# Performance work log

Hardware: AMD Instinct MI355X
Metric: run time of the kernel (lower is better)

Reference implementation:

```python
import jax, jax.numpy as jnp
from jax import lax
import numpy as np

D_MODEL = 2048
BATCH = 4
SEQ = 8192
DEPTH = 4
DEC_BATCH = 8
DEC_SEQ = 32
PAST_LEN = 1024

CHUNK = 64
CONV_DIM = D_MODEL // 4
CONV_WIDTH = 3
ATT_HEAD_DIM = 128
ATT_DIM = D_MODEL // 2
ATT_HEADS = ATT_DIM // ATT_HEAD_DIM
BAND_CHUNKS = 8
BAND_PAST = BAND_CHUNKS * CHUNK
BAND_LEN = BAND_PAST + CHUNK
MAX_REL = 128
ML_HEAD_DIM = 128
ML_DIM = D_MODEL // 4
ML_HEADS = ML_DIM // ML_HEAD_DIM
D_FF = 4 * D_MODEL
EPS = 1e-6
NEG_INF = -1e30
IN_SPLITS = (CONV_DIM, CONV_DIM, CONV_DIM, ATT_DIM, ATT_DIM, ATT_DIM, ML_DIM, ML_DIM, ML_DIM, ML_DIM, ML_HEADS, ML_HEADS)
IN_DIM = sum(IN_SPLITS)


def rmsnorm(x, g):
    xf = x.astype(jnp.float32)
    y = xf * lax.rsqrt(jnp.mean(xf * xf, axis=-1, keepdims=True) + EPS)
    return (y * g.astype(jnp.float32)).astype(x.dtype)


def split_proj(proj):
    idx = [int(i) for i in np.cumsum(IN_SPLITS)[:-1]]
    return jnp.split(proj, idx, axis=-1)


def short_conv(xa, gate_b, gate_c, conv_w, buf):
    u = gate_c * xa
    u_ext = jnp.concatenate([buf.astype(u.dtype), u], axis=1)
    L = u.shape[1]
    y = sum(conv_w[j] * u_ext[:, j:j + L] for j in range(CONV_WIDTH))
    return gate_b * y, u_ext[:, -(CONV_WIDTH - 1):]


def band_attention(q, k, v, q_pos, k_pos, k_valid, rel_bias):
    s = jnp.einsum('bqhd,bkhd->bhqk', q, k).astype(jnp.float32) * (ATT_HEAD_DIM ** -0.5)
    rel = jnp.clip(q_pos[:, None] - k_pos[None, :], -MAX_REL, MAX_REL) + MAX_REL
    s = s + rel_bias.astype(jnp.float32)[:, rel][None]
    s = jnp.where(k_valid[None, None, None, :], s, NEG_INF)
    p = jax.nn.softmax(s, axis=-1)
    return jnp.einsum('bhqk,bkhd->bqhd', p.astype(v.dtype), v)


def prompt_attention(q, k, v, rel_bias):
    B, L = q.shape[0], q.shape[1]
    nc = L // CHUNK
    pad = ((0, 0), (BAND_PAST, 0), (0, 0), (0, 0))
    kp = jnp.pad(k, pad)
    vp = jnp.pad(v, pad)

    def one_chunk(c):
        start = c * CHUNK
        qc = lax.dynamic_slice_in_dim(q, start, CHUNK, axis=1)
        kb = lax.dynamic_slice_in_dim(kp, start, BAND_LEN, axis=1)
        vb = lax.dynamic_slice_in_dim(vp, start, BAND_LEN, axis=1)
        q_pos = start + jnp.arange(CHUNK)
        k_pos = start - BAND_PAST + jnp.arange(BAND_LEN)
        return band_attention(qc, kb, vb, q_pos, k_pos, k_pos >= 0, rel_bias)

    out = lax.map(one_chunk, jnp.arange(nc))
    return out.transpose(1, 0, 2, 3, 4).reshape(B, L, ATT_HEADS, ATT_HEAD_DIM)


def mlstm_chunk(state, q, k, v, log_i, log_f):
    c0, n0, m0 = state
    L = q.shape[2]
    b = jnp.cumsum(log_f, axis=-1)
    causal = jnp.tril(jnp.ones((L, L), dtype=bool))
    d = jnp.where(causal, b[..., :, None] - b[..., None, :] + log_i[..., None, :], -jnp.inf)
    inter = b + m0[..., None]
    m = jnp.maximum(inter, jnp.max(d, axis=-1))
    w_intra = jnp.exp(d - m[..., None])
    w_inter = jnp.exp(inter - m)
    s = jnp.einsum('bhtd,bhsd->bhts', q, k) * w_intra
    num = w_inter[..., None] * jnp.einsum('bhtd,bhde->bhte', q, c0) + jnp.einsum('bhts,bhse->bhte', s, v)
    den = w_inter * jnp.einsum('bhtd,bhd->bht', q, n0) + jnp.sum(s, axis=-1)
    h = num / jnp.maximum(jnp.abs(den), jnp.exp(-m))[..., None]
    b_last = b[..., -1]
    g = b_last[..., None] - b + log_i
    m_new = jnp.maximum(b_last + m0, jnp.max(g, axis=-1))
    w_state = jnp.exp(g - m_new[..., None])
    decay = jnp.exp(b_last + m0 - m_new)
    kw = k * w_state[..., None]
    c_new = decay[..., None, None] * c0 + jnp.einsum('bhsd,bhse->bhde', kw, v)
    n_new = decay[..., None] * n0 + jnp.sum(kw, axis=2)
    return (c_new, n_new, m_new), h


def mlstm_prompt(q, k, v, li, lf):
    B, L = q.shape[0], q.shape[1]
    nc = L // CHUNK

    def to_chunks4(a):
        return a.reshape(B, nc, CHUNK, ML_HEADS, ML_HEAD_DIM).transpose(1, 0, 3, 2, 4)

    def to_chunks3(a):
        return a.reshape(B, nc, CHUNK, ML_HEADS).transpose(1, 0, 3, 2)

    init = (jnp.zeros((B, ML_HEADS, ML_HEAD_DIM, ML_HEAD_DIM), jnp.float32),
            jnp.zeros((B, ML_HEADS, ML_HEAD_DIM), jnp.float32),
            jnp.zeros((B, ML_HEADS), jnp.float32))

    def step(carry, xs):
        return mlstm_chunk(carry, *xs)

    xs = (to_chunks4(q), to_chunks4(k), to_chunks4(v), to_chunks3(li), to_chunks3(lf))
    final, h = lax.scan(step, init, xs)
    h = h.transpose(1, 0, 3, 2, 4).reshape(B, L, ML_HEADS, ML_HEAD_DIM)
    return h, final


def mlstm_sample(q, k, v, li, lf, state):
    st = tuple(a.astype(jnp.float32) for a in state)
    new_state, h = mlstm_chunk(st, q.transpose(0, 2, 1, 3), k.transpose(0, 2, 1, 3), v.transpose(0, 2, 1, 3),
                               li.transpose(0, 2, 1), lf.transpose(0, 2, 1))
    return h.transpose(0, 2, 1, 3), new_state


def trunk_layer(x, conv_buf, past_k, past_v, ml_state, norm_mix_g, w_in, conv_w, q_norm_g, k_norm_g, rel_bias,
                b_igate, b_fgate, mlstm_norm_g, w_out, norm_mlp_g, w_up, w_down):
    B, L, _ = x.shape
    h = rmsnorm(x, norm_mix_g)
    xa, gb, gc, q, k, v, mq, mk, mv, mo, ig, fg = split_proj(h @ w_in)
    ya, conv_new = short_conv(xa, gb, gc, conv_w, conv_buf)
    q = rmsnorm(q.reshape(B, L, ATT_HEADS, ATT_HEAD_DIM), q_norm_g)
    k = rmsnorm(k.reshape(B, L, ATT_HEADS, ATT_HEAD_DIM), k_norm_g)
    v = v.reshape(B, L, ATT_HEADS, ATT_HEAD_DIM)
    if past_k is None:
        att = prompt_attention(q, k, v, rel_bias)
        keep = min(BAND_PAST, L)
        k_rows, v_rows = k[:, L - keep:], v[:, L - keep:]
    else:
        lc = past_k.shape[1]
        kb = jnp.concatenate([past_k.astype(k.dtype), k], axis=1)
        vb = jnp.concatenate([past_v.astype(v.dtype), v], axis=1)
        k_pos = jnp.arange(-lc, L)
        att = band_attention(q, kb, vb, jnp.arange(L), k_pos, jnp.ones((lc + L,), dtype=bool), rel_bias)
        k_rows, v_rows = k, v
    mq = mq.reshape(B, L, ML_HEADS, ML_HEAD_DIM).astype(jnp.float32)
    mk = mk.reshape(B, L, ML_HEADS, ML_HEAD_DIM).astype(jnp.float32) * (ML_HEAD_DIM ** -0.5)
    mv = mv.reshape(B, L, ML_HEADS, ML_HEAD_DIM).astype(jnp.float32)
    li = (ig + b_igate).astype(jnp.float32)
    lf = jax.nn.log_sigmoid((fg + b_fgate).astype(jnp.float32))
    if ml_state is None:
        h_ml, ml_new = mlstm_prompt(mq, mk, mv, li, lf)
    else:
        h_ml, ml_new = mlstm_sample(mq, mk, mv, li, lf, ml_state)
    yc = rmsnorm(h_ml, mlstm_norm_g.reshape(ML_HEADS, ML_HEAD_DIM)).astype(x.dtype)
    yc = yc * jax.nn.sigmoid(mo).reshape(B, L, ML_HEADS, ML_HEAD_DIM)
    mixed = jnp.concatenate([ya, att.reshape(B, L, ATT_DIM), yc.reshape(B, L, ML_DIM)], axis=-1)
    x = x + mixed @ w_out
    h2 = rmsnorm(x, norm_mlp_g)
    x = x + jnp.square(jax.nn.relu(h2 @ w_up)) @ w_down
    return x, conv_new, k_rows, v_rows, ml_new


def setup_inputs(seed: int = 0) -> dict:
    key = jax.random.key(seed)
    ks = jax.random.split(key, 24)

    def nrm(k, shape, scale):
        return jax.random.normal(k, shape, jnp.float32) * scale

    att_rows = min(BAND_PAST, PAST_LEN)
    return {
        "x_prompt": nrm(ks[0], (BATCH, SEQ, D_MODEL), 1.0),
        "x_sample": nrm(ks[1], (DEC_BATCH, DEC_SEQ, D_MODEL), 1.0),
        "cache_att_k": nrm(ks[2], (DEPTH, DEC_BATCH, att_rows, ATT_HEADS, ATT_HEAD_DIM), 1.0),
        "cache_att_v": nrm(ks[3], (DEPTH, DEC_BATCH, att_rows, ATT_HEADS, ATT_HEAD_DIM), 1.0),
        "state_conv": nrm(ks[4], (DEPTH, DEC_BATCH, CONV_WIDTH - 1, CONV_DIM), 1.0),
        "state_mlstm_c": nrm(ks[5], (DEPTH, DEC_BATCH, ML_HEADS, ML_HEAD_DIM, ML_HEAD_DIM), 0.5),
        "state_mlstm_n": nrm(ks[6], (DEPTH, DEC_BATCH, ML_HEADS, ML_HEAD_DIM), 0.5),
        "state_mlstm_m": nrm(ks[7], (DEPTH, DEC_BATCH, ML_HEADS), 1.0),
        "norm_mix_g": 1.0 + nrm(ks[8], (DEPTH, D_MODEL), 0.05),
        "w_in": nrm(ks[9], (DEPTH, D_MODEL, IN_DIM), D_MODEL ** -0.5),
        "conv_w": nrm(ks[10], (DEPTH, CONV_WIDTH, CONV_DIM), CONV_WIDTH ** -0.5),
        "q_norm_g": 1.0 + nrm(ks[11], (DEPTH, ATT_HEAD_DIM), 0.05),
        "k_norm_g": 1.0 + nrm(ks[12], (DEPTH, ATT_HEAD_DIM), 0.05),
        "rel_bias": nrm(ks[13], (DEPTH, ATT_HEADS, 2 * MAX_REL + 1), 0.2),
        "b_igate": nrm(ks[14], (DEPTH, ML_HEADS), 0.1),
        "b_fgate": jnp.linspace(3.0, 6.0, ML_HEADS, dtype=jnp.float32)[None, :] + nrm(ks[15], (DEPTH, ML_HEADS), 0.1),
        "mlstm_norm_g": 1.0 + nrm(ks[16], (DEPTH, ML_DIM), 0.05),
        "w_out": nrm(ks[17], (DEPTH, D_MODEL, D_MODEL), D_MODEL ** -0.5),
        "norm_mlp_g": 1.0 + nrm(ks[18], (DEPTH, D_MODEL), 0.05),
        "w_up": nrm(ks[19], (DEPTH, D_MODEL, D_FF), D_MODEL ** -0.5),
        "w_down": nrm(ks[20], (DEPTH, D_FF, D_MODEL), D_FF ** -0.5),
    }


def reference(x_prompt, x_sample, cache_att_k, cache_att_v, state_conv, state_mlstm_c, state_mlstm_n, state_mlstm_m,
              norm_mix_g, w_in, conv_w, q_norm_g, k_norm_g, rel_bias, b_igate, b_fgate, mlstm_norm_g, w_out,
              norm_mlp_g, w_up, w_down):
    yp, ys = x_prompt, x_sample
    pc, pk, pv, pcc, pn, pm = [], [], [], [], [], []
    sc, sk, sv, scc, sn, sm = [], [], [], [], [], []
    for l in range(DEPTH):
        params = (norm_mix_g[l], w_in[l], conv_w[l], q_norm_g[l], k_norm_g[l], rel_bias[l], b_igate[l], b_fgate[l],
                  mlstm_norm_g[l], w_out[l], norm_mlp_g[l], w_up[l], w_down[l])
        zero_buf = jnp.zeros((yp.shape[0], CONV_WIDTH - 1, CONV_DIM), yp.dtype)
        yp, cb, kr, vr, (c_, n_, m_) = trunk_layer(yp, zero_buf, None, None, None, *params)
        pc.append(cb); pk.append(kr); pv.append(vr); pcc.append(c_); pn.append(n_); pm.append(m_)
        ys, cb, kr, vr, (c_, n_, m_) = trunk_layer(ys, state_conv[l], cache_att_k[l], cache_att_v[l],
                                                   (state_mlstm_c[l], state_mlstm_n[l], state_mlstm_m[l]), *params)
        sc.append(cb); sk.append(kr); sv.append(vr); scc.append(c_); sn.append(n_); sm.append(m_)
    p_conv, p_k, p_v = jnp.stack(pc), jnp.stack(pk), jnp.stack(pv)
    p_c, p_n, p_m = jnp.stack(pcc), jnp.stack(pn), jnp.stack(pm)
    s_conv, s_k, s_v = jnp.stack(sc), jnp.stack(sk), jnp.stack(sv)
    s_c, s_n, s_m = jnp.stack(scc), jnp.stack(sn), jnp.stack(sm)
    return (yp, ys, p_conv, p_k, p_v, p_c, p_n, p_m, s_conv, s_k, s_v, s_c, s_n, s_m)
```

## Files before the change

### kernel.hip

```cpp
#include <hip/hip_runtime.h>
#include <cstdio>
#include <cstdint>

#ifndef MK_PER_PHASE
#define MK_PER_PHASE 0
#endif

#ifndef PH_EN
#define PH_EN 0x3ff
#endif
#ifndef PE_EN
#define PE_EN 0xf
#endif
#ifndef WGM_B
#define WGM_B 4
#endif
#ifndef WGM_F
#define WGM_F 4
#endif
#ifndef WGM_H
#define WGM_H 4
#endif
#ifndef WGM_I
#define WGM_I 4
// ... 762 lines not shown
                const u32x4 xa = xa4[q], gb = gb4[q], gc = gc4[q];
                float u0[8] = {bflo(xa.x) * bflo(gc.x), bfhi(xa.x) * bfhi(gc.x), bflo(xa.y) * bflo(gc.y), bfhi(xa.y) * bfhi(gc.y),
                               bflo(xa.z) * bflo(gc.z), bfhi(xa.z) * bfhi(gc.z), bflo(xa.w) * bflo(gc.w), bfhi(xa.w) * bfhi(gc.w)};
                float gbf[8] = {bflo(gb.x), bfhi(gb.x), bflo(gb.y), bfhi(gb.y), bflo(gb.z), bfhi(gb.z), bflo(gb.w), bfhi(gb.w)};
                float y[8];
#pragma unroll
                for (int i = 0; i < 8; ++i) { y[i] = gbf[i] * (w0[i] * u2[i] + w1[i] * u1[i] + w2[i] * u0[i]); u2[i] = u1[i]; u1[i] = u0[i]; }
                u32x4 o; o.x = cvtpk(y[0], y[1]); o.y = cvtpk(y[2], y[3]); o.z = cvtpk(y[4], y[5]); o.w = cvtpk(y[6], y[7]);
                *(u32x4*)(MIX + (size_t)(rowb + t) * D + ch) = o;
                }
            }
            float* oc = nullptr;
            if (samp) oc = a.out + O_SCONV + (size_t)(l * SBATCH + b) * 2 * 512 + ch;
            else if (seg == NSEG - 1) oc = a.out + O_PCONV + (size_t)(l * NB + b) * 2 * 512 + ch;
            if (oc) {
                *(f32x4*)(oc) = (f32x4){u2[0], u2[1], u2[2], u2[3]}; *(f32x4*)(oc + 4) = (f32x4){u2[4], u2[5], u2[6], u2[7]};
                *(f32x4*)(oc + 512) = (f32x4){u1[0], u1[1], u1[2], u1[3]}; *(f32x4*)(oc + 516) = (f32x4){u1[4], u1[5], u1[6], u1[7]};
            }
        }
    }
}

__device__ __forceinline__ void phase_d(const Args& a, const Ctx& c_in0, int l) {
    const Ctx c = relaunder(c_in0);
    const float* CL = (const float*)(a.ws + WS_CLOC); const float* NL = (const float*)(a.ws + WS_NLOC); float* MSC = (float*)(a.ws + WS_MSC);
    bf16* C0 = (bf16*)(a.ws + WS_C0); float* N0 = (float*)(a.ws + WS_N0);
    LAS float* DEC = (LAS float*)(c.lds + SCR_OFF);
    LAS float* WLO = DEC + 512;
    LAS float* MFIN = WLO + 512;
    LAS float* MLO = MFIN + 16;
    LAS float* BLA = MLO + 512;
    __syncthreads();
    { const int u = c.tid; MLO[u] = MSC[(size_t)u * 4 + 0]; BLA[u] = MSC[(size_t)u * 4 + 1]; }
    __syncthreads();
    if (c.tid < 16) { const int bh = c.tid; float m = 0.f;
        for (int g = 0; g < NGRP; ++g) { const size_t u = (size_t)bh * NGRP + g; const float mloc = MLO[u], blast = BLA[u];
            const float mn = fmaxf(blast + m, mloc); DEC[bh * NGRP + g] = fast_exp(blast + m - mn); WLO[bh * NGRP + g] = fast_exp(mloc - mn);
            if (c.vcu == 0) MSC[u * 4 + 2] = m;
            m = mn; }
        MFIN[bh] = m; }
    __syncthreads();
    const unsigned gt = (unsigned)c.vcu * NTHREADS + c.tid, NT = (unsigned)c.G * NTHREADS;
    constexpr unsigned PER = (unsigned)HD * HD + HD;
    for (unsigned i = gt; i < 16u * PER; i += NT) {
        const int bh = (int)(i / PER); const int e = (int)(i % PER); const bool isn = e >= HD * HD; const int en = e - HD * HD;
        const float* src = isn ? NL + (size_t)bh * NGRP * HD + en : CL + (size_t)bh * NGRP * HD * HD + e;
        const size_t sstep = isn ? HD : (size_t)HD * HD;
        float x[NGRP];
#pragma unroll
        for (int g = 0; g < NGRP; ++g) x[g] = src[(size_t)g * sstep];
        float C = 0.f;
#pragma unroll
        for (int g = 0; g < NGRP; ++g) {
            const size_t u = (size_t)bh * NGRP + g;
            if (isn) N0[u * HD + en] = C; else C0[u * HD * HD + e] = (bf16)(cvtpk(C, 0.f) & 0xffffu);
            C = DEC[bh * NGRP + g] * C + WLO[bh * NGRP + g] * x[g];
        }
        const int b = bh >> 2, h = bh & 3;
        if (isn) a.out[O_PN + ((size_t)(l * NB + b) * MH + h) * HD + en] = C;
        else a.out[O_PC + ((size_t)(l * NB + b) * MH + h) * HD * HD + e] = C;
        if (e == 0) a.out[O_PM + (size_t)(l * NB + b) * MH + h] = MFIN[bh];
    }
}

constexpr float ATT_C = 0.088388347648318440f * LOG2E;
constexpr float THR2 = 8.f * LOG2E;
struct DmaMap { unsigned k0, k1, v0, v1; };
__device__ __forceinline__ DmaMap dma_map(int lane, int wave, int LD) {
    DmaMap m; unsigned kk_[2], vv_[2];
#pragma unroll
    for (int i = 0; i < 2; ++i) { const int o = (wave + 8 * i) * 1024 + lane * 16;
        const int row = o >> 8, c16 = ((o >> 4) & 15) ^ (row & 7); kk_[i] = (unsigned)(row * LD + c16 * 8) * 2u;
        const int sub = o >> 9, kk = ((sub >> 2) << 3) | ((o >> 6) & 7), k = (kk & ~0xC) | ((kk & 4) << 1) | ((kk & 8) >> 1), cc = ((sub & 3) << 5) | ((o & 63) >> 1); vv_[i] = (unsigned)(k * LD + cc) * 2u; }
    m.k0 = kk_[0]; m.k1 = kk_[1]; m.v0 = vv_[0]; m.v1 = vv_[1]; return m;
}
__device__ __forceinline__ void glds16s(const void* sbase, unsigned voff, unsigned lds_dst) { unsigned keep;
    asm volatile("s_mov_b32 %0, m0\n\ts_mov_b32 m0, %3\n\ts_nop 0\n\tglobal_load_lds_dwordx4 %1, %2\n\ts_mov_b32 m0, %0" : "=&s"(keep) : "v"(voff), "s"(sbase), "s"(lds_dst) : "memory"); }
__device__ __forceinline__ void dma_fill(LAS unsigned char* lds, int slot, int wave, const bf16* Ta, unsigned a0, unsigned a1, const bf16* Tb, unsigned b0, unsigned b1) {
    const unsigned d = (unsigned)(uintptr_t)lds + (unsigned)(slot * 32768 + wave * 1024);
    glds16s(Ta, a0, d); glds16s(Ta, a1, d + 8192u); glds16s(Tb, b0, d + 16384u); glds16s(Tb, b1, d + 24576u);
}
#define RING_WAIT_BAR(N) do { asm volatile("s_waitcnt vmcnt(" #N ") lgkmcnt(0)" ::: "memory"); __builtin_amdgcn_s_barrier(); asm volatile("" ::: "memory"); } while (0)

#define ATT_SCORE_SOFTMAX(j, slotk)                                                                                                           \
    {   const int K_lds = ldsb + (slotk) * 16384;                                                                                              \
        f32x16 p0, p1; qkt(p0, p1, K_lds, qr, r32, hi);                                                                                       \
        const int Rl = R0 + r32 - 64 * (j);                                                                                                   \
        const int relmin = R0 - 64 * (j) - 63;                                                                                                \
        if (relmin >= 128) { const float bc = BR[0];                                                                                           \
            _Pragma("unroll") for (int r = 0; r < 16; ++r) { p0[r] = fmaf(p0[r], ATT_C, bc); p1[r] = fmaf(p1[r], ATT_C, bc); }                \
        } else {                                                                                                                               \
            const LAS float* bp = BR + (64 + 128 - Rl + 4 * hi);                                                                               \
            _Pragma("unroll") for (int r = 0; r < 16; ++r) { p0[r] = fmaf(p0[r], ATT_C, bp[(r & 3) + 8 * (r >> 2)]); p1[r] = fmaf(p1[r], ATT_C, bp[32 + (r & 3) + 8 * (r >> 2)]); } \
        }                                                                                                                                      \
        const int nvalid = kend - 64 * (j);                                                                                                    \
        if (nvalid < 64) {                                                                                                                     \
            _Pragma("unroll") for (int r = 0; r < 16; ++r) { const int kk = crow(r, hi); if (kk >= nvalid) p0[r] = -1e30f; if (kk + 32 >= nvalid) p1[r] = -1e30f; } \
        }                                                                                                                                      \
        float pmax = p0[0];                                                                                                                    \
        _Pragma("unroll") for (int r = 1; r < 16; ++r) pmax = fmaxf(pmax, p0[r]);                                                              \
        _Pragma("unroll") for (int r = 0; r < 16; ++r) pmax = fmaxf(pmax, p1[r]);                                                              \
        pmax = half_swap_max(pmax);                                                                                                            \
        if (!__all(pmax - m_reg <= THR2)) {                                                                                                    \
            const float mn = fmaxf(m_reg, pmax); const float alpha = __builtin_amdgcn_exp2f(m_reg - mn); m_reg = mn;                           \
            l_reg *= alpha;                                                                                                                    \
            if (hi == 0) al_l[r32] = alpha; asm volatile("s_waitcnt lgkmcnt(0)" ::: "memory");                                               \
            _Pragma("unroll") for (int r = 0; r < 16; ++r) { const float al = al_l[crow(r, hi)];                                               \
                _Pragma("unroll") for (int d = 0; d < 4; ++d) o[d][r] *= al; }                                                                 \
        }                                                                                                                                      \
        float ps = 0.f;                                                                                                                        \
        _Pragma("unroll") for (int r = 0; r < 16; ++r) { p0[r] = __builtin_amdgcn_exp2f(p0[r] - m_reg); p1[r] = __builtin_amdgcn_exp2f(p1[r] - m_reg); ps += p0[r] + p1[r]; } \
        l_reg += half_swap_add(ps);                                                                                                            \
        PK4(p0, 0, pa0); PK4(p0, 8, pa1); PK4(p1, 0, pa2); PK4(p1, 8, pa3);                                                                    \
    }
__device__ __forceinline__ void attn_unit(const Ctx& c, const bf16* __restrict__ Qb, int LDQ, int qrow, const bf16* __restrict__ Kh, const bf16* __restrict__ Vh, int LDK, int NT, int alo, int ahi, int kend,
                                          int R0  , const float* __restrict__ bias_g, bf16* __restrict__ Ob, int LDO, bool do_store, const float* __restrict__ qgain = nullptr) {
    int tid = c.tid; asm volatile("" : "+v"(tid));
    const int wid = c.wave, lane = tid & 63, r32 = lane & 31, hi = lane >> 5;
    const int ldsb = (int)(uintptr_t)c.lds;
    constexpr int VRING = 49152;
    LAS float* wsf = (LAS float*)(c.lds + 114688) + wid * 64; LAS float* li_l = wsf; LAS float* al_l = wsf + 32;
    LAS float* BR = (LAS float*)(c.lds + SCR_OFF);
    asm volatile("s_waitcnt vmcnt(0) lgkmcnt(0)" ::: "memory"); __builtin_amdgcn_s_barrier(); asm volatile("" ::: "memory");
    if (tid < 321) { const int i = tid - 64; BR[tid] = bias_g[256 - (i < 0 ? 0 : i)] * LOG2E; }
    const DmaMap dm = dma_map(lane, wid, LDK);
    const size_t tile_step = (size_t)64 * LDK;
    float m_reg = -1e30f, l_reg = 0.f; f32x16 o[4] = {f32x16{}, f32x16{}, f32x16{}, f32x16{}}; bf16x8 qr[8];
    { const bf16* Qw = Qb + (size_t)(qrow + r32) * LDQ + hi * 8;
#pragma unroll
      for (int d0 = 0; d0 < 8; ++d0) qr[d0] = *(const bf16x8*)(Qw + d0 * 16); }
    if (qgain) {
        float f[8][8]; float ss = 0.f;
#pragma unroll
        for (int d0 = 0; d0 < 8; ++d0) { const u32x4 w = *reinterpret_cast<const u32x4*>(&qr[d0]);
            f[d0][0] = bflo(w.x); f[d0][1] = bfhi(w.x); f[d0][2] = bflo(w.y); f[d0][3] = bfhi(w.y); f[d0][4] = bflo(w.z); f[d0][5] = bfhi(w.z); f[d0][6] = bflo(w.w); f[d0][7] = bfhi(w.w);
#pragma unroll
            for (int i = 0; i < 8; ++i) ss += f[d0][i] * f[d0][i]; }
        ss = half_swap_add(ss);
        const float rq = fast_rsqrt(ss * (1.f / HD) + EPS);
#pragma unroll
        for (int d0 = 0; d0 < 8; ++d0) { const f32x4 g0 = *(const f32x4*)(qgain + d0 * 16 + hi * 8), g1 = *(const f32x4*)(qgain + d0 * 16 + hi * 8 + 4);
            u32x4 s; s.x = cvtpk(f[d0][0] * rq * g0[0], f[d0][1] * rq * g0[1]); s.y = cvtpk(f[d0][2] * rq * g0[2], f[d0][3] * rq * g0[3]);
            s.z = cvtpk(f[d0][4] * rq * g1[0], f[d0][5] * rq * g1[1]); s.w = cvtpk(f[d0][6] * rq * g1[2], f[d0][7] * rq * g1[3]);
            qr[d0] = *reinterpret_cast<bf16x8*>(&s); }
    }
    asm volatile("" ::: "memory");
    const unsigned dbase = (unsigned)ldsb + (unsigned)wid * 1024u;
#define ATT_FILL(kt_, vt_, sk_, sv_) do { const unsigned dk_ = dbase + (unsigned)(sk_) * 16384u, dv_ = dbase + VRING + (unsigned)(sv_) * 16384u; \
        glds16s(kt_, dm.k0, dk_); glds16s(kt_, dm.k1, dk_ + 8192u); glds16s(vt_, dm.v0, dv_); glds16s(vt_, dm.v1, dv_ + 8192u); } while (0)
    ATT_FILL(Kh, Vh, 0, 0);
    ATT_FILL(Kh + tile_step, Vh + tile_step, 1, 1);
    const bf16* kt = Kh + 2 * tile_step; const bf16* vt = Vh + 2 * tile_step;
    const bool skew = wid >= 4;
    bf16x8 pa0 = bf16x8{}, pa1 = bf16x8{}, pa2 = bf16x8{}, pa3 = bf16x8{};
    int sk = 0, sv = 0;
    for (int j = 0; j < NT; ++j) {
        if (j + 1 < NT) RING_WAIT_BAR(4); else RING_WAIT_BAR(0);
        if (j + 2 < NT) { const int fk = sk >= 1 ? sk - 1 : 2, fv = sv >= 2 ? sv - 2 : sv + 2; ATT_FILL(kt, vt, fk, fv); kt += tile_step; vt += tile_step; }
        const bool act = (j >= alo && j <= ahi);
        if (skew && (j - 1 >= alo && j - 1 <= ahi)) { const int svp = sv >= 1 ? sv - 1 : 3; pv_d0(o, ldsb + VRING + svp * 16384 + v_rd_base(lane), pa0, pa1, pa2, pa3); }
        if (act) { ATT_SCORE_SOFTMAX(j, sk); }
        if (!skew && act) pv_d0(o, ldsb + VRING + sv * 16384 + v_rd_base(lane), pa0, pa1, pa2, pa3);
        sk = sk == 2 ? 0 : sk + 1; sv = (sv + 1) & 3;
    }
    if (skew && (NT - 1 >= alo && NT - 1 <= ahi)) { const int svp = sv >= 1 ? sv - 1 : 3; pv_d0(o, ldsb + VRING + svp * 16384 + v_rd_base(lane), pa0, pa1, pa2, pa3); }
#undef ATT_FILL
    if (hi == 0) li_l[r32] = l_reg;
    RING_WAIT_BAR(0);
    const int ost = ldsb + wid * 8192;
#pragma unroll
    for (int r = 0; r < 16; ++r) { const int orow = crow(r, hi); const float rl = __builtin_amdgcn_rcpf(li_l[orow]);
#pragma unroll
        for (int d0 = 0; d0 < 4; ++d0) *(LAS bf16*)(uintptr_t)(unsigned)(ost + orow * 256 + (d0 * 32 + r32) * 2) = (bf16)(cvtpk(o[d0][r] * rl, 0.f) & 0xffffu); }
    asm volatile("s_waitcnt lgkmcnt(0)" ::: "memory");
    if (do_store) {
#pragma unroll
        for (int i = 0; i < 8; ++i) { const int ch = i * 64 + lane, row = ch >> 4, c16 = ch & 15;
            const u32x4 w = *(const LAS u32x4*)(uintptr_t)(unsigned)(ost + row * 256 + c16 * 16);
            *(u32x4*)(Ob + (size_t)(qrow + row) * LDO + c16 * 8) = w; }
    }
}
#undef ATT_SCORE_SOFTMAX

__device__ __forceinline__ void m3_unit(const Args& a, const Ctx& c, int l, int unit) {
    const int g = unit & 31, bh = unit >> 5, b = bh >> 2, h = bh & 3;
    const bf16* PROJ = (const bf16*)(a.ws + WS_BIG); bf16* MIX = (bf16*)(a.ws + WS_H);
    const float* GATE = (const float*)(a.ws + WS_GATE);
    int tid = c.tid; asm volatile("" : "+v"(tid));
    const int wid = c.wave, lane = tid & 63, r32 = lane & 31, hi = lane >> 5;
    LAS float* scr = (LAS float*)(c.lds + SCR_OFF);
    LAS float* A_S = scr;
    LAS float* M_T = scr + 256;
    LAS float* B_T = scr + 512;
    LAS float* N0L = scr + 768;
    LAS float* TOT = scr + 896;
    const int ldsb = (int)(uintptr_t)c.lds;
    LAS float* wsf = (LAS float*)(c.lds + 98304) + wid * 64;
    const int row0 = b * SEQ + g * 256;
    const float m0 = ((const float*)(a.ws + WS_MSC))[(size_t)unit * 4 + 2];
    asm volatile("s_waitcnt vmcnt(0) lgkmcnt(0)" ::: "memory"); __builtin_amdgcn_s_barrier(); asm volatile("" ::: "memory");
    const DmaMap dm = dma_map(lane, wid, NPROJ); const DmaMap dc = dma_map(lane, wid, HD);
    const bf16* kt = PROJ + (size_t)row0 * NPROJ + C_MK + h * HD; const bf16* vt = PROJ + (size_t)row0 * NPROJ + C_MV + h * HD;
    const bf16* C0 = (const bf16*)(a.ws + WS_C0) + (size_t)unit * HD * HD;
    const size_t tile_step = (size_t)64 * NPROJ;
    dma_fill(c.lds, 0, wid, kt, dm.k0, dm.k1, vt, dm.v0, dm.v1);
    dma_fill(c.lds, 1, wid, kt + tile_step, dm.k0, dm.k1, vt + tile_step, dm.v0, dm.v1);
    float li = 0.f, lf = 0.f;
    if (tid < 256) { li = GATE[(size_t)(row0 + tid) * 8 + h]; lf = GATE[(size_t)(row0 + tid) * 8 + 4 + h]; }
    if (tid < 128) N0L[tid] = ((const float*)(a.ws + WS_N0))[(size_t)unit * HD + tid];
    const float bc = scan256_sum(lf, tid, lane, wid, TOT);
    const float as = li - bc;
    const float cm = scan256_max(tid < 256 ? as : -3.0e38f, tid, lane, wid, TOT);
    if (tid < 256) { A_S[tid] = as; M_T[tid] = fmaxf(m0, cm); B_T[tid] = bc; }
    bf16x8 qr[8];
    const int trow = wid * 32 + r32;
    { const bf16* Qw = PROJ + (size_t)(row0 + trow) * NPROJ + C_MQ + h * HD + hi * 8;
#pragma unroll
      for (int d0 = 0; d0 < 8; ++d0) qr[d0] = *(const bf16x8*)(Qw + d0 * 16); }
    __syncthreads();
    const float Mt = M_T[trow];
    f32x16 o[4] = {f32x16{}, f32x16{}, f32x16{}, f32x16{}};
    float rowsum = 0.f, qn = 0.f;
    const float winter = fast_exp(m0 - Mt);
    const int ci = wid >> 1;
    int slot = 0;
#pragma unroll 1
    for (int j = 0; j < 4; ++j) {
        RING_WAIT_BAR(4);
        { const int fs = slot >= 1 ? slot - 1 : 2;
          if (j + 2 < 4) dma_fill(c.lds, fs, wid, kt + (size_t)(j + 2) * tile_step, dm.k0, dm.k1, vt + (size_t)(j + 2) * tile_step, dm.v0, dm.v1);
          else if (j == 2) dma_fill(c.lds, fs, wid, C0, dc.v0, dc.v1, C0 + 64 * HD, dc.v0, dc.v1); }
        const int S_lds = ldsb + slot * 32768;
        int r32l = r32; asm volatile("" : "+v"(r32l));
        if (j <= ci) {
            f32x16 p0, p1; qkt(p0, p1, S_lds, qr, r32l, hi);
#pragma unroll
            for (int r = 0; r < 16; ++r) { const int s0 = 64 * j + crow(r, hi), s1 = s0 + 32;
                const float w0 = (s0 <= trow) ? fast_exp(A_S[s0] - Mt) * 0.08838834764831845f : 0.f, w1 = (s1 <= trow) ? fast_exp(A_S[s1] - Mt) * 0.08838834764831845f : 0.f;
                p0[r] *= w0; p1[r] *= w1; rowsum += p0[r] + p1[r]; }
            bf16x8 pa0, pa1, pa2, pa3;
            PK4(p0, 0, pa0); PK4(p0, 8, pa1); PK4(p1, 0, pa2); PK4(p1, 8, pa3);
            pv_d0(o, S_lds + 16384 + v_rd_base(lane), pa0, pa1, pa2, pa3);
        }
        slot = slot == 2 ? 0 : slot + 1;
    }
    RING_WAIT_BAR(0);
    {
        const int S_lds = ldsb + slot * 32768;
// ... 83 lines not shown
    if (tid < 128) N0[tid] = a.state_n[sidx * HD + tid];
    if (wid == 0) {
        const int t = lane & 31; const float m0 = a.state_m[sidx];
        const float li = GATE[(size_t)(row0 + t) * 8 + h], lf = GATE[(size_t)(row0 + t) * 8 + 4 + h];
        float bc = lf;
#pragma unroll
        for (int o = 1; o < 32; o <<= 1) { const float x = shup(bc, o, lane); if ((lane & 31) >= o) bc += x; }
        const float as = li - bc; float cm = as;
#pragma unroll
        for (int o = 1; o < 32; o <<= 1) { const float x = shup(cm, o, lane); if ((lane & 31) >= o) cm = fmaxf(cm, x); }
        const float blast = __int_as_float(__builtin_amdgcn_ds_bpermute(31 << 2, __float_as_int(bc))), amax = __int_as_float(__builtin_amdgcn_ds_bpermute(31 << 2, __float_as_int(cm)));
        const float Mt = fmaxf(m0, cm), mnew = fmaxf(blast + m0, blast + amax);
        if (lane < 32) { A_S[t] = as; B_T[t] = bc; M_T[t] = Mt; WST[t] = fast_exp(blast + as - mnew); WIN[t] = fast_exp(m0 - Mt); }
        if (lane == 0) { SC[0] = m0; SC[1] = blast; SC[2] = mnew; SC[3] = fast_exp(blast + m0 - mnew); }
    }
    __syncthreads();
    for (int i = tid; i < 1024; i += NTHREADS) { const int t = i >> 5, s = i & 31; float d = 0.f;
        if (s <= t) {
#pragma unroll 8
            for (int k = 0; k < 128; k += 4) { const f32x4 q4 = *(const LAS f32x4*)(Q + t * P + k), k4 = *(const LAS f32x4*)(Kk + s * P + k); d += (q4.x * k4.x + q4.y * k4.y) + (q4.z * k4.z + q4.w * k4.w); }
            d *= fast_exp(A_S[s] - M_T[t]); }
        S[t * 33 + s] = d; }
    __syncthreads();
    if (tid < 32) { const int t = tid; float qn = 0.f, rs = 0.f;
        for (int k = 0; k < 128; ++k) qn += Q[t * P + k] * N0[k];
        for (int s = 0; s < 32; ++s) rs += S[t * 33 + s];
        const float den = WIN[t] * qn + rs; DEN[t] = 1.0f / fmaxf(fabsf(den), fast_exp(-(B_T[t] + M_T[t]))); }
    const int e = tid & 127, tg = tid >> 7;
    { float acc[8];
#pragma unroll
      for (int i = 0; i < 8; ++i) acc[i] = 0.f;
      for (int d0 = 0; d0 < 128; d0 += 16) { float cv[16];
#pragma unroll
          for (int j = 0; j < 16; ++j) cv[j] = C0[(size_t)(d0 + j) * HD + e];
#pragma unroll
          for (int j = 0; j < 16; j += 4)
#pragma unroll
              for (int i = 0; i < 8; ++i) { const f32x4 q4 = *(const LAS f32x4*)(Q + (tg * 8 + i) * P + d0 + j); acc[i] += (q4.x * cv[j] + q4.y * cv[j + 1]) + (q4.z * cv[j + 2] + q4.w * cv[j + 3]); } }
      __syncthreads();
#pragma unroll
      for (int i = 0; i < 8; ++i) { const int t = tg * 8 + i; float v = acc[i] * WIN[t];
          for (int s = 0; s <= t; ++s) v += S[t * 33 + s] * V[s * P + e];
          HB[t * P + e] = v * DEN[t]; } }
    __syncthreads();
    { const int t = tid >> 4, e0 = (tid & 15) * 8; float ss = 0.f;
      const f32x4 h0 = *(const LAS f32x4*)(HB + t * P + e0), h1 = *(const LAS f32x4*)(HB + t * P + e0 + 4);
      ss = (h0.x * h0.x + h0.y * h0.y) + (h0.z * h0.z + h0.w * h0.w) + (h1.x * h1.x + h1.y * h1.y) + (h1.z * h1.z + h1.w * h1.w);
      ss += shx(ss, 1, lane); ss += shx(ss, 2, lane); ss += shx(ss, 4, lane); ss += shx(ss, 8, lane);
      const float rstd = fast_rsqrt(ss * (1.f / HD) + EPS);
      const u32x4 mo = *(const u32x4*)(PROJ + (size_t)(row0 + t) * NPROJ + C_MO + h * HD + e0);
      const float* gn = a.mlstm_norm_g + (size_t)l * 512 + h * HD + e0;
      const f32x4 g0 = *(const f32x4*)gn, g1 = *(const f32x4*)(gn + 4);
      float y[8] = {h0.x * g0.x, h0.y * g0.y, h0.z * g0.z, h0.w * g0.w, h1.x * g1.x, h1.y * g1.y, h1.z * g1.z, h1.w * g1.w};
      const float mf[8] = {bflo(mo.x), bfhi(mo.x), bflo(mo.y), bfhi(mo.y), bflo(mo.z), bfhi(mo.z), bflo(mo.w), bfhi(mo.w)};
#pragma unroll
      for (int k = 0; k < 8; ++k) y[k] = y[k] * rstd * (1.0f / (1.0f + fast_exp(-mf[k])));
      u32x4 w; w.x = cvtpk(y[0], y[1]); w.y = cvtpk(y[2], y[3]); w.z = cvtpk(y[4], y[5]); w.w = cvtpk(y[6], y[7]);
      *(u32x4*)(MIX + (size_t)(row0 + t) * D + 1536 + h * HD + e0) = w; }
    { const float decay = SC[3]; const int dg = tg * 32; float acc[32];
#pragma unroll
      for (int i = 0; i < 32; ++i) acc[i] = C0[(size_t)(dg + i) * HD + e] * decay;
      for (int s = 0; s < 32; ++s) { const float vv = V[s * P + e] * WST[s];
#pragma unroll
          for (int i = 0; i < 32; i += 4) { const f32x4 k4 = *(const LAS f32x4*)(Kk + s * P + dg + i); acc[i] += k4.x * vv; acc[i + 1] += k4.y * vv; acc[i + 2] += k4.z * vv; acc[i + 3] += k4.w * vv; } }
      float* oc = a.out + O_SC + sidx * HD * HD;
#pragma unroll
      for (int i = 0; i < 32; ++i) oc[(size_t)(dg + i) * HD + e] = acc[i];
      if (tid < 128) { float v = decay * N0[tid]; for (int s = 0; s < 32; ++s) v += WST[s] * Kk[s * P + tid]; a.out[O_SN + sidx * HD + tid] = v; }
      if (tid == 0) a.out[O_SM + sidx] = SC[2]; }
}

__device__ __forceinline__ void phase_e(const Args& a, const Ctx& c_in0, int l) {
    const Ctx c = relaunder(c_in0);
    const bf16* PROJ = (const bf16*)(a.ws + WS_BIG); bf16* MIX = (bf16*)(a.ws + WS_H);
    constexpr int NATT = NB * NH * 32;
#if (PE_EN & 1)
    for (int u = c.vcu; u < NATT; u += c.G) {
        const int gq = u & 31, bhh = u >> 5, b = bhh >> 3, h = bhh & 7;
        const int c0 = 4 * gq, jstart = c0 >= 8 ? 0 : 8 - c0, NT = 12 - jstart, ci = c.wave >> 1;
        const int krow0 = b * SEQ + (c0 - 8 + jstart) * 64;
        const int alo = ci - jstart, ahi = ci + 8 - jstart;
        const int R0 = (ci + 8 - jstart) * 64 + (c.wave & 1) * 32;
        attn_unit(c, PROJ + (size_t)(b * SEQ + c0 * 64) * NPROJ + C_Q + h * HD, NPROJ, c.wave * 32, PROJ + (size_t)krow0 * NPROJ + C_K + h * HD, PROJ + (size_t)krow0 * NPROJ + C_V + h * HD, NPROJ,
                  NT, alo < 0 ? 0 : alo, ahi, NT * 64, R0, a.rel_bias + (size_t)(l * NH + h) * 257, MIX + (size_t)(b * SEQ + c0 * 64) * D + 512 + h * HD, D, true);
    }
#endif
#if (PE_EN & 4)
    for (int u = c.vcu; u < 16 * NGRP; u += c.G) m3_unit(a, c, l, u);
#endif
}
__device__ __forceinline__ void sample_kv_prep(const Args& a, const Ctx& c, int l, int b, int h) {
    int tid = c.tid; asm volatile("" : "+v"(tid));
    const int lane = tid & 63, row = tid >> 4, c8 = (tid & 15) * 8;
    const bf16* PROJ = (const bf16*)(a.ws + WS_BIG);
    bf16* SK = (bf16*)(a.ws + WS_SK + (size_t)(l & 1) * SKV_IMG); bf16* SV = (bf16*)(a.ws + WS_SV + (size_t)(l & 1) * SKV_IMG);
    const size_t ro = (size_t)(MP + b * SSEQ + row) * NPROJ + h * HD + c8;
    const u32x4 kq = *(const u32x4*)(PROJ + ro + C_K), vq = *(const u32x4*)(PROJ + ro + C_V);
    float x[8] = {bflo(kq.x), bfhi(kq.x), bflo(kq.y), bfhi(kq.y), bflo(kq.z), bfhi(kq.z), bflo(kq.w), bfhi(kq.w)};
    float ss = 0.f;
#pragma unroll
    for (int i = 0; i < 8; ++i) ss += x[i] * x[i];
    ss += shx(ss, 1, lane); ss += shx(ss, 2, lane); ss += shx(ss, 4, lane); ss += shx(ss, 8, lane);
    const float rk = fast_rsqrt(ss * (1.f / HD) + EPS);
    const float* gk = a.k_norm_g + l * HD + c8; const f32x4 g0 = *(const f32x4*)gk, g1 = *(const f32x4*)(gk + 4);
    x[0] *= rk * g0[0]; x[1] *= rk * g0[1]; x[2] *= rk * g0[2]; x[3] *= rk * g0[3]; x[4] *= rk * g1[0]; x[5] *= rk * g1[1]; x[6] *= rk * g1[2]; x[7] *= rk * g1[3];
    u32x4 o; o.x = cvtpk(x[0], x[1]); o.y = cvtpk(x[2], x[3]); o.z = cvtpk(x[4], x[5]); o.w = cvtpk(x[6], x[7]);
    const size_t io = ((size_t)b * SKV_ROWS + 512 + row) * 1024 + h * HD + c8;
    *(u32x4*)(SK + io) = o; *(u32x4*)(SV + io) = vq;
    const size_t oo = ((size_t)(l * SBATCH + b) * SSEQ + row) * 1024 + h * HD + c8;
    float* ok = a.out + O_SK + oo; float* ov = a.out + O_SV + oo;
    *(f32x4*)ok = (f32x4){x[0], x[1], x[2], x[3]}; *(f32x4*)(ok + 4) = (f32x4){x[4], x[5], x[6], x[7]};
    *(f32x4*)ov = (f32x4){bflo(vq.x), bfhi(vq.x), bflo(vq.y), bfhi(vq.y)}; *(f32x4*)(ov + 4) = (f32x4){bflo(vq.z), bfhi(vq.z), bflo(vq.w), bfhi(vq.w)};
    asm volatile("s_waitcnt vmcnt(0)" ::: "memory"); __syncthreads();
}
__device__ __forceinline__ void sample_mixers(const Args& a, const Ctx& c, int l) {
    const bf16* PROJ = (const bf16*)(a.ws + WS_BIG); bf16* MIX = (bf16*)(a.ws + WS_H);
#if (PE_EN & 2)
    for (int su = c.vcu; su < SBATCH * NH; su += c.G) {
        const int b = su >> 3, h = su & 7;
        sample_kv_prep(a, c, l, b, h);
        const bf16* SK = (const bf16*)(a.ws + WS_SK + (size_t)(l & 1) * SKV_IMG) + (size_t)b * SKV_ROWS * 1024 + h * HD; const bf16* SV = (const bf16*)(a.ws + WS_SV + (size_t)(l & 1) * SKV_IMG) + (size_t)b * SKV_ROWS * 1024 + h * HD;
        attn_unit(c, PROJ + (size_t)(MP + b * SSEQ) * NPROJ + C_Q + h * HD, NPROJ, 0, SK, SV, 1024, 9, 0, 8, 544, 512, a.rel_bias + (size_t)(l * NH + h) * 257,
                  MIX + (size_t)(MP + b * SSEQ) * D + 512 + h * HD, D, c.wave == 0, a.q_norm_g + l * HD);
    }
#endif
#if (PE_EN & 8)
    for (int u = c.vcu - SBATCH * NH; u >= 0 && u < SBATCH * MH; u += c.G) ms_unit(a, c, l, u);
#endif
    __syncthreads();
}
typedef const __attribute__((address_space(4))) Args* KArgP;
#if defined(__HIP_DEVICE_COMPILE__)
__device__ __forceinline__ Args get_args() { KArgP p = (KArgP)__builtin_amdgcn_kernarg_segment_ptr(); asm volatile("" : "+s"(p)); return *p; }
#else
__device__ Args get_args();
#endif
__global__ void __launch_bounds__(NTHREADS, 2) fwd(Args args) {
    extern __shared__ __attribute__((aligned(16))) unsigned char lds_raw[];
    Ctx c; c.lds = (LAS unsigned char*)lds_raw; c.wave = __builtin_amdgcn_readfirstlane((int)threadIdx.x >> 6); c.tid = hw_tid(c.wave); c.lane = c.tid & 63;
    c.G = gridDim.x; { const int bx = blockIdx.x; c.vcu = (c.G % 8 == 0) ? (bx % 8) * (c.G / 8) + bx / 8 : bx; }
    volatile LAS unsigned* MISC = (volatile LAS unsigned*)(c.lds + MISC_OFF);
    { const int t0 = hw_tid(c.wave); if (t0 < 16) MISC[t0] = 0u; }
    __syncthreads();
    unsigned* barw = (unsigned*)(get_args().ws + WS_CTL) + 4096;
    XcdBarrier bar; bar.bar = barw; bar.x = 0; bar.st = nullptr;
    const int lo = args.ph_lo, hi = args.ph_hi;
    const bool multi = (hi - lo) > 1;
    if (multi) bar = xcd_barrier_post(barw, MISC + 8, hw_tid(c.wave) == 0);
#define IN(k) (lo <= (k) && (k) < hi)
#define SEAM(k) do { if (IN(k) && IN((k) + 1)) xcd_barrier(bar.bar, bar.x, bar.st, c.wave); } while (0)
    for (int l = 0; l < DEPTH; ++l) {
        const int pb = l * NPH_LAYER;
        if (IN(pb + 0)) {
#if (PH_EN >> 1) & 1
            { const Args A_ = get_args(); phase_norm<true>(A_, c, l); }
#if (PH_DUP >> 1) & 1
            { __syncthreads(); const Args A_ = get_args(); phase_norm<true>(A_, c, l); }
#endif
#endif
 __syncthreads(); SEAM(pb + 0); }
        if (IN(pb + 1)) {
            const Args A_ = get_args(); bf16* H = (bf16*)(A_.ws + WS_H); bf16* BIG = (bf16*)(A_.ws + WS_BIG);
            bf16* XBp = (bf16*)(A_.ws + WS_XB); const float* RS = (const float*)(A_.ws + WS_RSTD);
            pg8::Gemm g{XBp, (const bf16*)(A_.ws + WS_WIN), MP, NPROJ, D}; pg8::StaticOrder S; S.init(MP, NPROJ, c.G, (int)blockIdx.x, WGM_B);
            pg8::EpiProj E{BIG, NPROJ, A_.q_norm_g + l * HD, A_.k_norm_g + l * HD, (LAS float*)(c.lds + SCR_OFF), RS};

#if (PH_EN >> 2) & 1
// ... 115 lines not shown
```

Before: 13.16 ms.

## Rotate attention KV tile order per unit and overlap fills with scoring

The KV tile walk in the band-attention unit gets a per-unit rotation offset, so different query groups start on different key tiles, which is meant to spread global/L2 traffic. The initial DMA fills move ahead of the bias-table load and Q preparation, and the barrier no longer waits on vmcnt. The per-step prefetch now issues after the QK^T MMA inside the score block rather than before it, and skewed PV uses a tracked previous-active flag. Inline-asm fma/add and register fences are added to pin instruction scheduling. The rotation changes the order in which tiles are accumulated in the online softmax, so low-order rounding can differ.

```diff
diff --git a/kernel.hip b/kernel.hip
--- a/kernel.hip
+++ b/kernel.hip
@@ -868,19 +868,22 @@
 }
 #define RING_WAIT_BAR(N) do { asm volatile("s_waitcnt vmcnt(" #N ") lgkmcnt(0)" ::: "memory"); __builtin_amdgcn_s_barrier(); asm volatile("" ::: "memory"); } while (0)
 
+__device__ __forceinline__ float fma_s(float a, float b, float c) { float d; asm("v_fma_f32 %0, %1, %2, %3" : "=v"(d) : "v"(a), "v"(b), "v"(c)); return d; }
+__device__ __forceinline__ float add_s(float a, float b) { float d; asm("v_add_f32 %0, %1, %2" : "=v"(d) : "v"(a), "v"(b)); return d; }
 #define ATT_SCORE_SOFTMAX(j, slotk)                                                                                                           \
     {   const int K_lds = ldsb + (slotk) * 16384;                                                                                              \
         f32x16 p0, p1; qkt(p0, p1, K_lds, qr, r32, hi);                                                                                       \
+        STEP_FILL();                                                             \
         const int Rl = R0 + r32 - 64 * (j);                                                                                                   \
         const int relmin = R0 - 64 * (j) - 63;                                                                                                \
         if (relmin >= 128) { const float bc = BR[0];                                                                                           \
-            _Pragma("unroll") for (int r = 0; r < 16; ++r) { p0[r] = fmaf(p0[r], ATT_C, bc); p1[r] = fmaf(p1[r], ATT_C, bc); }                \
+            _Pragma("unroll") for (int r = 0; r < 16; ++r) { p0[r] = fma_s(p0[r], ATT_C, bc); p1[r] = fma_s(p1[r], ATT_C, bc); }                \
         } else {                                                                                                                               \
             const LAS float* bp = BR + (64 + 128 - Rl + 4 * hi);                                                                               \
-            _Pragma("unroll") for (int r = 0; r < 16; ++r) { p0[r] = fmaf(p0[r], ATT_C, bp[(r & 3) + 8 * (r >> 2)]); p1[r] = fmaf(p1[r], ATT_C, bp[32 + (r & 3) + 8 * (r >> 2)]); } \
+            _Pragma("unroll") for (int r = 0; r < 16; ++r) { p0[r] = fma_s(p0[r], ATT_C, bp[(r & 3) + 8 * (r >> 2)]); p1[r] = fma_s(p1[r], ATT_C, bp[32 + (r & 3) + 8 * (r >> 2)]); } \
         }                                                                                                                                      \
         const int nvalid = kend - 64 * (j);                                                                                                    \
-        if (nvalid < 64) {                                                                                                                     \
+        if (nvalid < 64) { asm volatile("" ::: "memory");                           \
             _Pragma("unroll") for (int r = 0; r < 16; ++r) { const int kk = crow(r, hi); if (kk >= nvalid) p0[r] = -1e30f; if (kk + 32 >= nvalid) p1[r] = -1e30f; } \
         }                                                                                                                                      \
         float pmax = p0[0];                                                                                                                    \
@@ -895,22 +898,29 @@
                 _Pragma("unroll") for (int d = 0; d < 4; ++d) o[d][r] *= al; }                                                                 \
         }                                                                                                                                      \
         float ps = 0.f;                                                                                                                        \
-        _Pragma("unroll") for (int r = 0; r < 16; ++r) { p0[r] = __builtin_amdgcn_exp2f(p0[r] - m_reg); p1[r] = __builtin_amdgcn_exp2f(p1[r] - m_reg); ps += p0[r] + p1[r]; } \
+        _Pragma("unroll") for (int r = 0; r < 16; ++r) { p0[r] = __builtin_amdgcn_exp2f(p0[r] - m_reg); p1[r] = __builtin_amdgcn_exp2f(p1[r] - m_reg); ps = add_s(ps, add_s(p0[r], p1[r])); } \
         l_reg += half_swap_add(ps);                                                                                                            \
         PK4(p0, 0, pa0); PK4(p0, 8, pa1); PK4(p1, 0, pa2); PK4(p1, 8, pa3);                                                                    \
     }
 __device__ __forceinline__ void attn_unit(const Ctx& c, const bf16* __restrict__ Qb, int LDQ, int qrow, const bf16* __restrict__ Kh, const bf16* __restrict__ Vh, int LDK, int NT, int alo, int ahi, int kend,
-                                          int R0  , const float* __restrict__ bias_g, bf16* __restrict__ Ob, int LDO, bool do_store, const float* __restrict__ qgain = nullptr) {
+                                          int R0  , const float* __restrict__ bias_g, bf16* __restrict__ Ob, int LDO, bool do_store, const float* __restrict__ qgain = nullptr, int rot = 0) {
     int tid = c.tid; asm volatile("" : "+v"(tid));
     const int wid = c.wave, lane = tid & 63, r32 = lane & 31, hi = lane >> 5;
     const int ldsb = (int)(uintptr_t)c.lds;
     constexpr int VRING = 49152;
     LAS float* wsf = (LAS float*)(c.lds + 114688) + wid * 64; LAS float* li_l = wsf; LAS float* al_l = wsf + 32;
     LAS float* BR = (LAS float*)(c.lds + SCR_OFF);
-    asm volatile("s_waitcnt vmcnt(0) lgkmcnt(0)" ::: "memory"); __builtin_amdgcn_s_barrier(); asm volatile("" ::: "memory");
-    if (tid < 321) { const int i = tid - 64; BR[tid] = bias_g[256 - (i < 0 ? 0 : i)] * LOG2E; }
+    asm volatile("s_waitcnt lgkmcnt(0)" ::: "memory"); __builtin_amdgcn_s_barrier(); asm volatile("" ::: "memory");
     const DmaMap dm = dma_map(lane, wid, LDK);
     const size_t tile_step = (size_t)64 * LDK;
+    const unsigned dbase = (unsigned)ldsb + (unsigned)wid * 1024u;
+#define ATT_FILL(kt_, vt_, sk_, sv_) do { const unsigned dk_ = dbase + (unsigned)(sk_) * 16384u, dv_ = dbase + VRING + (unsigned)(sv_) * 16384u; \
+        glds16s(kt_, dm.k0, dk_); glds16s(kt_, dm.k1, dk_ + 8192u); glds16s(vt_, dm.v0, dv_); glds16s(vt_, dm.v1, dv_ + 8192u); } while (0)
+#define TIDX(s_) ((s_) + rot - (((s_) + rot) >= NT ? NT : 0))
+    { const int t0_ = TIDX(0), t1_ = TIDX(1);
+      ATT_FILL(Kh + t0_ * tile_step, Vh + t0_ * tile_step, 0, 0);
+      ATT_FILL(Kh + t1_ * tile_step, Vh + t1_ * tile_step, 1, 1); }
+    if (tid < 321) { const int i = tid - 64; BR[tid] = bias_g[256 - (i < 0 ? 0 : i)] * LOG2E; }
     float m_reg = -1e30f, l_reg = 0.f; f32x16 o[4] = {f32x16{}, f32x16{}, f32x16{}, f32x16{}}; bf16x8 qr[8];
     { const bf16* Qw = Qb + (size_t)(qrow + r32) * LDQ + hi * 8;
 #pragma unroll
@@ -930,26 +940,27 @@
             s.z = cvtpk(f[d0][4] * rq * g1[0], f[d0][5] * rq * g1[1]); s.w = cvtpk(f[d0][6] * rq * g1[2], f[d0][7] * rq * g1[3]);
             qr[d0] = *reinterpret_cast<bf16x8*>(&s); }
     }
+#pragma unroll
+    for (int d0 = 0; d0 < 8; ++d0) { u32x4 w = *reinterpret_cast<u32x4*>(&qr[d0]); asm volatile("" : "+v"(w)); qr[d0] = *reinterpret_cast<bf16x8*>(&w); }
     asm volatile("" ::: "memory");
-    const unsigned dbase = (unsigned)ldsb + (unsigned)wid * 1024u;
-#define ATT_FILL(kt_, vt_, sk_, sv_) do { const unsigned dk_ = dbase + (unsigned)(sk_) * 16384u, dv_ = dbase + VRING + (unsigned)(sv_) * 16384u; \
-        glds16s(kt_, dm.k0, dk_); glds16s(kt_, dm.k1, dk_ + 8192u); glds16s(vt_, dm.v0, dv_); glds16s(vt_, dm.v1, dv_ + 8192u); } while (0)
-    ATT_FILL(Kh, Vh, 0, 0);
-    ATT_FILL(Kh + tile_step, Vh + tile_step, 1, 1);
-    const bf16* kt = Kh + 2 * tile_step; const bf16* vt = Vh + 2 * tile_step;
     const bool skew = wid >= 4;
     bf16x8 pa0 = bf16x8{}, pa1 = bf16x8{}, pa2 = bf16x8{}, pa3 = bf16x8{};
     int sk = 0, sv = 0;
+    bool pact = false;
     for (int j = 0; j < NT; ++j) {
         if (j + 1 < NT) RING_WAIT_BAR(4); else RING_WAIT_BAR(0);
-        if (j + 2 < NT) { const int fk = sk >= 1 ? sk - 1 : 2, fv = sv >= 2 ? sv - 2 : sv + 2; ATT_FILL(kt, vt, fk, fv); kt += tile_step; vt += tile_step; }
-        const bool act = (j >= alo && j <= ahi);
-        if (skew && (j - 1 >= alo && j - 1 <= ahi)) { const int svp = sv >= 1 ? sv - 1 : 3; pv_d0(o, ldsb + VRING + svp * 16384 + v_rd_base(lane), pa0, pa1, pa2, pa3); }
-        if (act) { ATT_SCORE_SOFTMAX(j, sk); }
+#define STEP_FILL() do { if (j + 2 < NT) { const int fk = sk >= 1 ? sk - 1 : 2, fv = sv >= 2 ? sv - 2 : sv + 2; const int tf = TIDX(j + 2); ATT_FILL(Kh + tf * tile_step, Vh + tf * tile_step, fk, fv); } } while (0)
+        const int jt = TIDX(j);
+        const bool act = (jt >= alo && jt <= ahi);
+        if (skew && pact) { const int svp = sv >= 1 ? sv - 1 : 3; pv_d0(o, ldsb + VRING + svp * 16384 + v_rd_base(lane), pa0, pa1, pa2, pa3); }
+        pact = act;
+        if (act) { ATT_SCORE_SOFTMAX(jt, sk); } else STEP_FILL();
         if (!skew && act) pv_d0(o, ldsb + VRING + sv * 16384 + v_rd_base(lane), pa0, pa1, pa2, pa3);
         sk = sk == 2 ? 0 : sk + 1; sv = (sv + 1) & 3;
     }
-    if (skew && (NT - 1 >= alo && NT - 1 <= ahi)) { const int svp = sv >= 1 ? sv - 1 : 3; pv_d0(o, ldsb + VRING + svp * 16384 + v_rd_base(lane), pa0, pa1, pa2, pa3); }
+    if (skew && pact) { const int svp = sv >= 1 ? sv - 1 : 3; pv_d0(o, ldsb + VRING + svp * 16384 + v_rd_base(lane), pa0, pa1, pa2, pa3); }
+#undef STEP_FILL
+#undef TIDX
 #undef ATT_FILL
     if (hi == 0) li_l[r32] = l_reg;
     RING_WAIT_BAR(0);
@@ -1199,7 +1210,8 @@
         const int alo = ci - jstart, ahi = ci + 8 - jstart;
         const int R0 = (ci + 8 - jstart) * 64 + (c.wave & 1) * 32;
         attn_unit(c, PROJ + (size_t)(b * SEQ + c0 * 64) * NPROJ + C_Q + h * HD, NPROJ, c.wave * 32, PROJ + (size_t)krow0 * NPROJ + C_K + h * HD, PROJ + (size_t)krow0 * NPROJ + C_V + h * HD, NPROJ,
-                  NT, alo < 0 ? 0 : alo, ahi, NT * 64, R0, a.rel_bias + (size_t)(l * NH + h) * 257, MIX + (size_t)(b * SEQ + c0 * 64) * D + 512 + h * HD, D, true);
+                  NT, alo < 0 ? 0 : alo, ahi, NT * 64, R0, a.rel_bias + (size_t)(l * NH + h) * 257, MIX + (size_t)(b * SEQ + c0 * 64) * D + 512 + h * HD, D, true, nullptr,
+                  gq >= 2 ? (8 * gq + 8) % 12 : 0);
     }
 #endif
 #if (PE_EN & 4)
```

Result: no change. 13.12 ms (-0.3%).
